# Kernel optimization log

Measured on AMD Instinct MI355X. Metric: run time of the kernel, lower is better.

The kernel has to match this reference:

```python
"""Hybrid bidirectional encoder layer with parallel head groups (Hymba-style).

One combined input projection feeds three token-mixer head groups that all read the
same RMS-normalised input:
  A: grouped-query attention, per-head RMS-normalised q/k, 2-D axial rotary positions
     over the token grid, dense bidirectional, swept in 128-query blocks;
  B: LongNet-style dilated sliding-window attention, 3 head groups with (window, dilation)
     = (128,1), (512,4), (2048,16), keys gathered by stride, T5 relative-position bias,
     group outputs weighted by their softmax denominators;
  M: cross-attention into 256 memory tokens.
Each group output is RMS-normalised, concatenated, and sent through one output
projection; sandwich RMSNorm around the mixer and around a squared-ReLU MLP.

Inputs:  x_prompt (BATCH, SEQ, D_MODEL), x_sample (DEC_BATCH, DEC_SEQ, D_MODEL),
         mem_prompt (BATCH, 256, D_MODEL), mem_sample (DEC_BATCH, 256, D_MODEL), weights.
Outputs: (y_prompt (BATCH, SEQ, D_MODEL), y_sample (DEC_BATCH, DEC_SEQ, D_MODEL)).
"""
import math
import jax, jax.numpy as jnp
from jax import lax
import numpy as np


D_MODEL = 2048
BATCH = 4
SEQ = 2048
DEPTH = 1
DEC_BATCH = 16
DEC_SEQ = 2048

HEAD_DIM = 128
N_HEADS_A = 6
N_KV_A = 2
GQA_GROUP = N_HEADS_A // N_KV_A
DIL_PAIRS = ((128, 1), (512, 4), (2048, 16))
N_DIL = len(DIL_PAIRS)
HEADS_PER_DIL = 2
N_HEADS_B = N_DIL * HEADS_PER_DIL
N_HEADS_M = 4
N_MEM = 256
WIDTH_A = N_HEADS_A * HEAD_DIM
WIDTH_B = N_HEADS_B * HEAD_DIM
WIDTH_M = N_HEADS_M * HEAD_DIM
MIX_WIDTH = WIDTH_A + WIDTH_B + WIDTH_M
IN_SIZES = (WIDTH_A, N_KV_A * HEAD_DIM, N_KV_A * HEAD_DIM, WIDTH_B, WIDTH_B, WIDTH_B, WIDTH_M)
IN_COLS = sum(IN_SIZES)
IN_SPLITS = tuple(int(c) for c in np.cumsum(IN_SIZES)[:-1])
D_FF = 4 * D_MODEL
GRID_W = 64
ROPE_THETA = 10000.0
ROPE_AXIS_DIM = HEAD_DIM // 2
ROPE_PAIRS = ROPE_AXIS_DIM // 2
NUM_BUCKETS = 32
MAX_DISTANCE = 1024
Q_BLOCK = 128
EPS = 1e-6
NEG_INF = -1e30
ATTN_SCALE = HEAD_DIM ** -0.5


def rms_norm(x, g):
    xf = x.astype(jnp.float32)
    y = xf * lax.rsqrt(jnp.mean(jnp.square(xf), axis=-1, keepdims=True) + EPS)
    return (y * g.astype(jnp.float32)).astype(x.dtype)


def t5_bucket(rel):
    """Bidirectional T5 bucket of rel = key_pos - query_pos (int32)."""
    nb = NUM_BUCKETS // 2
    max_exact = nb // 2
    base = jnp.where(rel > 0, nb, 0)
    n = jnp.abs(rel)
    nf = jnp.maximum(n, 1).astype(jnp.float32)
    large = max_exact + (jnp.log(nf / max_exact) / math.log(MAX_DISTANCE / max_exact)
                         * (nb - max_exact)).astype(jnp.int32)
    large = jnp.minimum(large, nb - 1)
    return base + jnp.where(n < max_exact, n, large)


def axial_rope_tables(seq_len):
    rows = seq_len // GRID_W
    row = jnp.repeat(jnp.arange(rows), GRID_W).astype(jnp.float32)
    col = jnp.tile(jnp.arange(GRID_W), rows).astype(jnp.float32)
    inv = ROPE_THETA ** (-(2.0 * jnp.arange(ROPE_PAIRS, dtype=jnp.float32)) / ROPE_AXIS_DIM)
    ang_r = (row[:, None] * inv)[:, None, :]
    ang_c = (col[:, None] * inv)[:, None, :]
    return jnp.cos(ang_r), jnp.sin(ang_r), jnp.cos(ang_c), jnp.sin(ang_c)


def _rotate(a, cos, sin):
    a1, a2 = a[..., :ROPE_PAIRS], a[..., ROPE_PAIRS:]
    return jnp.concatenate([a1 * cos - a2 * sin, a2 * cos + a1 * sin], axis=-1)


def apply_axial_rope(x, cos_r, sin_r, cos_c, sin_c):
    xf = x.astype(jnp.float32)
    xr = _rotate(xf[..., :ROPE_AXIS_DIM], cos_r, sin_r)
    xc = _rotate(xf[..., ROPE_AXIS_DIM:], cos_c, sin_c)
    return jnp.concatenate([xr, xc], axis=-1).astype(x.dtype)


def gqa_attention(q, k, v):
    B, S = q.shape[0], q.shape[1]
    nblk = S // Q_BLOCK
    qg = q.reshape(B, nblk, Q_BLOCK, N_KV_A, GQA_GROUP, HEAD_DIM).transpose(1, 0, 2, 3, 4, 5)

    def block(qi):
        s = jnp.einsum("bqkgd,bskd->bkgqs", qi, k).astype(jnp.float32) * ATTN_SCALE
        p = jax.nn.softmax(s, axis=-1).astype(v.dtype)
        return jnp.einsum("bkgqs,bskd->bqkgd", p, v)

    o = lax.map(block, qg)
    return o.transpose(1, 0, 2, 3, 4, 5).reshape(B, S, WIDTH_A)


def dilated_group(q, k, v, bias_tab, window, dil):
    """Bidirectional dilated sliding-window attention for one (window, dilation) group.

    q/k/v: (B, S, H, D). Query t attends to t + j*dil for |j| <= window // (2*dil).
    Positions are gathered by stride into dil residue subsequences, where the pattern is a
    dense band of half-width n_side, evaluated in banded blocks of n_side queries.
    Returns output (B, S, H, D) and log softmax denominator (B, S, H).
    """
    B, S, H, Dh = q.shape
    n_side = window // (2 * dil)
    band = n_side
    L = S // dil
    Lp = -(-L // band) * band
    nb = Lp // band

    def to_sub(x):
        x = x.reshape(B, L, dil, H, Dh).transpose(0, 2, 1, 3, 4)
        return jnp.pad(x, ((0, 0), (0, 0), (0, Lp - L), (0, 0), (0, 0)))

    def to_band(x):
        xp = jnp.pad(x, ((0, 0), (0, 0), (band, band), (0, 0), (0, 0)))
        xp = xp.reshape(B, dil, nb + 2, band, H, Dh)
        return jnp.concatenate([xp[:, :, :-2], xp[:, :, 1:-1], xp[:, :, 2:]], axis=3)

    qs = to_sub(q).reshape(B, dil, nb, band, H, Dh)
    kb = to_band(to_sub(k))
    vb = to_band(to_sub(v))

    i = jnp.arange(band)
    j = jnp.arange(3 * band)
    rel = j[None, :] - band - i[:, None]
    key_m = jnp.arange(nb)[:, None, None] * band - band + j[None, None, :]
    valid = (jnp.abs(rel) <= n_side)[None] & (key_m >= 0) & (key_m < L)
    bias = bias_tab[t5_bucket(rel * dil)].astype(jnp.float32).transpose(2, 0, 1)

    s = jnp.einsum("bcnqhd,bcnkhd->bcnhqk", qs, kb).astype(jnp.float32) * ATTN_SCALE
    s = jnp.where(valid[None, None, :, None], s + bias[None, None, None], NEG_INF)
    lse = jax.nn.logsumexp(s, axis=-1)
    p = jnp.exp(s - lse[..., None]).astype(v.dtype)
    o = jnp.einsum("bcnhqk,bcnkhd->bcnqhd", p, vb)
    o = o.reshape(B, dil, Lp, H, Dh)[:, :, :L].transpose(0, 2, 1, 3, 4).reshape(B, S, H, Dh)
    lse = lse.transpose(0, 1, 2, 4, 3).reshape(B, dil, Lp, H)[:, :, :L]
    lse = lse.transpose(0, 2, 1, 3).reshape(B, S, H)
    return o, lse


def dilated_attention(q, k, v, rel_bias):
    B, S = q.shape[0], q.shape[1]
    shp = (B, S, N_DIL, HEADS_PER_DIL, HEAD_DIM)
    q, k, v = q.reshape(shp), k.reshape(shp), v.reshape(shp)
    tab = rel_bias.reshape(NUM_BUCKETS, N_DIL, HEADS_PER_DIL)
    outs, lses = [], []
    for g, (window, dil) in enumerate(DIL_PAIRS):
        o, lse = dilated_group(q[:, :, g], k[:, :, g], v[:, :, g], tab[:, g], window, dil)
        outs.append(o)
        lses.append(lse)
    alpha = jax.nn.softmax(jnp.stack(lses), axis=0)
    o = alpha[..., None] * jnp.stack(outs).astype(jnp.float32)
    return o.transpose(1, 2, 0, 3, 4).reshape(B, S, WIDTH_B).astype(q.dtype)


def memory_attention(q, mem, mem_norm, w_mem_kv):
    B, S = q.shape[0], q.shape[1]
    q = q.reshape(B, S, N_HEADS_M, HEAD_DIM)
    kv = (rms_norm(mem, mem_norm) @ w_mem_kv).reshape(B, mem.shape[1], 2, N_HEADS_M, HEAD_DIM)
    s = jnp.einsum("bshd,bmhd->bhsm", q, kv[:, :, 0]).astype(jnp.float32) * ATTN_SCALE
    p = jax.nn.softmax(s, axis=-1).astype(q.dtype)
    return jnp.einsum("bhsm,bmhd->bshd", p, kv[:, :, 1]).reshape(B, S, WIDTH_M)


def encoder_layer(x, mem, rel_bias, pre_mix_norm, w_in, q_norm_a, k_norm_a, mem_norm,
                  w_mem_kv, out_norm_a, out_norm_b, out_norm_m, w_out, post_mix_norm,
                  pre_ffn_norm, w_up, w_down, post_ffn_norm):
    B, S, _ = x.shape
    h = rms_norm(x, pre_mix_norm)
    qa, ka, va, qb, kb, vb, qm = jnp.split(h @ w_in, IN_SPLITS, axis=-1)

    cos_r, sin_r, cos_c, sin_c = axial_rope_tables(S)
    qa = apply_axial_rope(rms_norm(qa.reshape(B, S, N_HEADS_A, HEAD_DIM), q_norm_a), cos_r, sin_r, cos_c, sin_c)
    ka = apply_axial_rope(rms_norm(ka.reshape(B, S, N_KV_A, HEAD_DIM), k_norm_a), cos_r, sin_r, cos_c, sin_c)
    o_a = gqa_attention(qa, ka, va.reshape(B, S, N_KV_A, HEAD_DIM))

    o_b = dilated_attention(qb, kb, vb, rel_bias)

    o_m = memory_attention(qm, mem, mem_norm, w_mem_kv)

    mix = jnp.concatenate([rms_norm(o_a, out_norm_a), rms_norm(o_b, out_norm_b),
                           rms_norm(o_m, out_norm_m)], axis=-1)
    x = x + rms_norm(mix @ w_out, post_mix_norm)

    h = rms_norm(x, pre_ffn_norm)
    u = jnp.square(jax.nn.relu(h @ w_up))
    return x + rms_norm(u @ w_down, post_ffn_norm)


def setup_inputs(seed: int = 0) -> dict:
    key = jax.random.key(seed)
    ks = jax.random.split(key, 24)

    def nrm(k, shape, scale):
        return jax.random.normal(k, shape, jnp.float32) * scale

    def gain(k, shape):
        return 1.0 + 0.02 * jax.random.normal(k, shape, jnp.float32)

    return {
        "x_prompt": nrm(ks[0], (BATCH, SEQ, D_MODEL), 1.0),
        "x_sample": nrm(ks[1], (DEC_BATCH, DEC_SEQ, D_MODEL), 1.0),
        "mem_prompt": nrm(ks[2], (BATCH, N_MEM, D_MODEL), 1.0),
        "mem_sample": nrm(ks[3], (DEC_BATCH, N_MEM, D_MODEL), 1.0),
        "rel_bias": nrm(ks[4], (NUM_BUCKETS, N_HEADS_B), 0.5),
        "pre_mix_norm": gain(ks[5], (DEPTH, D_MODEL)),
        "w_in": nrm(ks[6], (DEPTH, D_MODEL, IN_COLS), D_MODEL ** -0.5),
        "q_norm_a": gain(ks[7], (DEPTH, HEAD_DIM)),
        "k_norm_a": gain(ks[8], (DEPTH, HEAD_DIM)),
        "mem_norm": gain(ks[9], (DEPTH, D_MODEL)),
        "w_mem_kv": nrm(ks[10], (DEPTH, D_MODEL, 2 * WIDTH_M), D_MODEL ** -0.5),
        "out_norm_a": gain(ks[11], (DEPTH, WIDTH_A)),
        "out_norm_b": gain(ks[12], (DEPTH, WIDTH_B)),
        "out_norm_m": gain(ks[13], (DEPTH, WIDTH_M)),
        "w_out": nrm(ks[14], (DEPTH, MIX_WIDTH, D_MODEL), MIX_WIDTH ** -0.5),
        "post_mix_norm": gain(ks[15], (DEPTH, D_MODEL)),
        "pre_ffn_norm": gain(ks[16], (DEPTH, D_MODEL)),
        "w_up": nrm(ks[17], (DEPTH, D_MODEL, D_FF), D_MODEL ** -0.5),
        "w_down": nrm(ks[18], (DEPTH, D_FF, D_MODEL), D_FF ** -0.5),
        "post_ffn_norm": gain(ks[19], (DEPTH, D_MODEL)),
    }


def reference(x_prompt, x_sample, mem_prompt, mem_sample, rel_bias, pre_mix_norm, w_in,
              q_norm_a, k_norm_a, mem_norm, w_mem_kv, out_norm_a, out_norm_b, out_norm_m,
              w_out, post_mix_norm, pre_ffn_norm, w_up, w_down, post_ffn_norm):
    def trunk(x, mem):
        for l in range(DEPTH):
            x = encoder_layer(x, mem, rel_bias, pre_mix_norm[l], w_in[l], q_norm_a[l],
                              k_norm_a[l], mem_norm[l], w_mem_kv[l], out_norm_a[l],
                              out_norm_b[l], out_norm_m[l], w_out[l], post_mix_norm[l],
                              pre_ffn_norm[l], w_up[l], w_down[l], post_ffn_norm[l])
        return x

    y_prompt = trunk(x_prompt, mem_prompt)
    y_sample = trunk(x_sample, mem_sample)
    return (y_prompt, y_sample)
```

## Files before the change

kernel.hip:

```cpp
#include <hip/hip_runtime.h>
#include <hip/hip_cooperative_groups.h>
#include <cstdio>
#include <cstdint>
namespace cg = cooperative_groups;
#ifndef REP_GEMM
#define REP_GEMM 1
#endif
#ifndef REP_ATTN
#define REP_ATTN 1
#endif
#ifndef REP_ROW
#define REP_ROW 1
#endif
namespace pg8 {
#define PG8_LAS __attribute__((address_space(3)))
typedef unsigned short bf16_t;
typedef short bf16x8 __attribute__((ext_vector_type(8)));
typedef float f32x4 __attribute__((ext_vector_type(4)));
typedef unsigned u32x4 __attribute__((ext_vector_type(4)));
constexpr int BM = 256, BK = 64, HALF = 128, HTB = HALF * BK * 2  , STAGE_BYTES = 8 * HTB, NXCD = 8, WGM = 8;

__host__ __device__ __forceinline__ int lds_byte(int r, int c) { const int st = (r >> 4) * 2 + (c >> 5), rr = r & 15, cc = c & 31, ob = rr * 64 + cc * 2; return st * 1024 + (ob ^ (((ob >> 9) & 1) << 5)); }
__host__ __device__ __forceinline__ void stage_rc(int b, int& R, int& C) { const int st = b / 1024, sb = b % 1024, swz = sb ^ (((sb >> 9) & 1) << 5); R = (st >> 1) * 16 + swz / 64; C = (st & 1) * 32 + (swz % 64) / 2; }
__host__ __device__ __forceinline__ int perm32(int rho) { const int n = rho >> 4, i = rho & 15; return 8 * (i >> 2) + 4 * n + (i & 3); }
// ... 2 lines not shown
struct Gemm { const bf16_t* A; const bf16_t* Bt; int M, N, K; };

struct StaticOrder {
    int nM, nN, nwg, G, c;
    __host__ __device__ void init(int M, int N, int G_, int c_) { nM = M / BM; nN = N / BM; nwg = nM * nN; G = G_; c = c_; }
    __host__ __device__ bool next(int i, Unit& u) const {
#if REP_GEMM > 1
        { const int per = nwg / G; if (i >= per * REP_GEMM) return false; i = i % per; }
#endif
        const long L = (long)i * G + c; if (L >= nwg) return false;
        int wgid = (int)L; { const int q = nwg / NXCD, r = nwg % NXCD, xcd = wgid % NXCD, off = wgid / NXCD; wgid = (xcd < r ? xcd * (q + 1) : r * (q + 1) + (xcd - r) * q) + off; }
        const int nig = WGM * nN, gid = wgid / nig, fm = gid * WGM, gsz = (nM - fm) < WGM ? (nM - fm) : WGM;
        u.pm = fm + ((wgid % nig) % gsz); u.pn = (wgid % nig) / gsz; return true;
    }
    __device__ __forceinline__ void a_ready(const Unit&) const {}
    __device__ __forceinline__ void done(const Unit&) const {}
};

__device__ __forceinline__ unsigned cvt_pk_bf16(float lo, float hi) { unsigned r; asm volatile("v_cvt_pk_bf16_f32 %0, %1, %2" : "=v"(r) : "v"(lo), "v"(hi)); return r; }
typedef float f32x2 __attribute__((ext_vector_type(2)));
template <int ACT, bool MEMSPLIT> struct EpiOut {
    static constexpr bool PERM = true, AFTER_DRAIN = false;
    static constexpr int SPLIT_PM = 160, SPLIT_PN = 16;
    bf16_t* O; int ldc; bf16_t* O2; int ldc2;
    __device__ __forceinline__ void operator()(const f32x4 (&acc)[2][2][4][2], const Unit& u, int wr, int wc, int fr, int fq) const {
        int row0 = u.pm * BM + wr * 64 + fr; int colt = u.pn * BM; bf16_t* base = O; int ld = ldc;
        if (MEMSPLIT) { if (u.pm >= SPLIT_PM) { base = O2; ld = ldc2; row0 -= SPLIT_PM * BM; colt -= SPLIT_PN * BM; } }
        const int col0 = colt + wc * 32 + 8 * fq;
#pragma unroll
        for (int ai = 0; ai < 2; ++ai)
#pragma unroll
            for (int m = 0; m < 4; ++m) { bf16_t* rowp = base + (size_t)(row0 + ai * HALF + m * 16) * ld + col0;
#pragma unroll
                for (int bj = 0; bj < 2; ++bj) { f32x4 v0 = acc[ai][bj][m][0], v1 = acc[ai][bj][m][1];
                    if (ACT == 2) {
#pragma unroll
                        for (int e = 0; e < 4; ++e) { const float a = fmaxf(v0[e], 0.f), b = fmaxf(v1[e], 0.f); v0[e] = a * a; v1[e] = b * b; } }
                    u32x4 w; w.x = cvt_pk_bf16(v0[0], v0[1]); w.y = cvt_pk_bf16(v0[2], v0[3]); w.z = cvt_pk_bf16(v1[0], v1[1]); w.w = cvt_pk_bf16(v1[2], v1[3]);
                    *(u32x4*)(rowp + bj * HALF) = w; } }
    }
};
struct OrderWithMem {
    StaticOrder so; int nextra;
    __host__ __device__ bool next(int i, Unit& u) const {
#if REP_GEMM > 1
        const int per = so.nwg / so.G; if (i < per * REP_GEMM) return so.next(i, u);
        const long L = (long)(i - per * (REP_GEMM - 1)) * so.G + so.c;
#else
        const long L = (long)i * so.G + so.c; if (L < so.nwg) return so.next(i, u);
#endif
        const int e = (int)(L - so.nwg); if (e >= nextra) return false;
        u.pm = 160 + e % 20; u.pn = 16 + e / 20; return true;
    }
    __device__ __forceinline__ void a_ready(const Unit&) const {}
    __device__ __forceinline__ void done(const Unit&) const {}
};

template <class Epi, class Sched, bool ALIGN_EPI = false, bool SP2 = false>
__device__ __forceinline__ void gemm_phase(PG8_LAS unsigned char* lds, const Gemm g, const Sched& S, const Epi& E) {
    const int tid = threadIdx.x, wid = __builtin_amdgcn_readfirstlane(tid >> 6), lane = tid & 63, wr = wid >> 2, wc = wid & 3, fr = lane & 15, fq = lane >> 4;
    const int K = g.K, nt = K / BK;
    unsigned voffA[2], voffB[2];
#pragma unroll
    for (int i = 0; i < 2; ++i) { int R, C; stage_rc(tid * 16 + i * 8192, R, C); const int Rb = Epi::PERM ? ((R & ~31) + perm32(R & 31)) : R;
        voffA[i] = (unsigned)(R * K + C) * 2u; voffB[i] = (unsigned)(Rb * K + C) * 2u; }
    const size_t kstep = (size_t)(BK * 2);
    const size_t hstep = (size_t)HALF * K * 2;
    const size_t tstep = 2 * hstep;
    const unsigned ldsw = (unsigned)wid * 1024u;
    const int aoff = lds_byte(wr * 64 + fr, fq * 8), boff = lds_byte(wc * 32 + fr, fq * 8);
#define PG8_SA(b, h) (((b) * 2 + (h)) * HTB)
#define PG8_SB(b, h) ((4 + (b) * 2 + (h)) * HTB)
#define PG8_STAGE(bufoff, gbase, voff) do { _Pragma("unroll") for (int _i = 0; _i < 2; ++_i) \
        __builtin_amdgcn_global_load_lds((const unsigned*)((const char*)(gbase) + (voff)[_i]), (PG8_LAS unsigned*)(lds + (bufoff) + ldsw + _i * 8192), 16, 0, 0); } while (0)
#define PG8_LDA(dst, b, h) do { _Pragma("unroll") for (int m = 0; m < 4; ++m) _Pragma("unroll") for (int k = 0; k < 2; ++k) dst[m][k] = *(const PG8_LAS bf16x8*)(lds + PG8_SA(b, h) + aoff + m * 2048 + k * 1024); } while (0)
#define PG8_LDB(dst, b, h) do { _Pragma("unroll") for (int n = 0; n < 2; ++n) _Pragma("unroll") for (int k = 0; k < 2; ++k) dst[n][k] = *(const PG8_LAS bf16x8*)(lds + PG8_SB(b, h) + boff + n * 2048 + k * 1024); } while (0)
#define PG8_MMA(ai, bj, At, Bt) do { __builtin_amdgcn_s_setprio(1); _Pragma("unroll") for (int m = 0; m < 4; ++m) _Pragma("unroll") for (int n = 0; n < 2; ++n) _Pragma("unroll") for (int k = 0; k < 2; ++k) \
        acc[ai][bj][m][n] = __builtin_amdgcn_mfma_f32_16x16x32_bf16(Bt[n][k], At[m][k], acc[ai][bj][m][n], 0, 0, 0); __builtin_amdgcn_s_setprio(0); } while (0)
#define PG8_WAIT_V(n) asm volatile("s_waitcnt vmcnt(" #n ")" ::: "memory")
#define PG8_WAIT_L(n) asm volatile("s_waitcnt lgkmcnt(" #n ")" ::: "memory")
#define PG8_BAR __builtin_amdgcn_s_barrier()
#define PG8_SCHED __builtin_amdgcn_sched_barrier(0)
    Unit cur, nxt; int ui = 0;
    if (!S.next(0, cur)) return;
    f32x4 acc[2][2][4][2];
#pragma unroll
    for (int a = 0; a < 2; ++a)
#pragma unroll
        for (int b = 0; b < 2; ++b)
#pragma unroll
            for (int m = 0; m < 4; ++m)
#pragma unroll
                for (int n = 0; n < 2; ++n) acc[a][b][m][n] = (f32x4){0.f, 0.f, 0.f, 0.f};
    bf16x8 At[4][2], B0[2][2], B1[2][2];
    const char* cA = (const char*)g.A + (size_t)cur.pm * tstep; const char* cB = (const char*)g.Bt + (size_t)cur.pn * tstep;
    S.a_ready(cur);
    if constexpr (SP2) {
        PG8_STAGE(PG8_SB(0, 0), cB, voffB); PG8_STAGE(PG8_SB(0, 1), cB + hstep, voffB); PG8_STAGE(PG8_SA(0, 0), cA, voffA); PG8_STAGE(PG8_SA(0, 1), cA + hstep, voffA);
        if (wr == 1) PG8_BAR;
        PG8_WAIT_V(2); PG8_BAR;
        PG8_STAGE(PG8_SB(1, 0), cB + kstep, voffB); PG8_STAGE(PG8_SA(1, 0), cA + kstep, voffA); PG8_STAGE(PG8_SB(1, 1), cB + hstep + kstep, voffB);
        PG8_WAIT_V(6); PG8_BAR;
    } else {
        PG8_STAGE(PG8_SB(0, 0), cB, voffB); PG8_STAGE(PG8_SA(0, 0), cA, voffA); PG8_STAGE(PG8_SB(0, 1), cB + hstep, voffB); PG8_STAGE(PG8_SA(0, 1), cA + hstep, voffA);
        if (wr == 1) PG8_BAR;
        PG8_WAIT_V(4); PG8_BAR;
// ... 217 lines not shown
  pv_d0(o, vb0, pa0, pa1, pa2, pa3); MASK(pB0, pB1, NT - 1); partialSM(pB0, pB1, m_reg, mnB, alB);
  __syncthreads(); RESC(alB);
  finishSM(pB0, pB1, alB, l_reg, pa0, pa1, pa2, pa3); SBAR();
  pv_d0(o, vb0 + (int)SHM_V, pa0, pa1, pa2, pa3);
  if (hi == 0) li_l[r32] = l_reg; asm volatile("s_waitcnt lgkmcnt(0)" ::: "memory");
  float rli[16];
#pragma unroll
  for (int r = 0; r < 16; ++r) rli[r] = __builtin_amdgcn_rcpf(li_l[crow(r, hi)]);
#pragma unroll
  for (int r = 0; r < 16; ++r) { const int qo = wid * QBLK + crow(r, hi);
    long ot = qo; if (MODE == 1) ot = two ? ((qo & 127) * dil + (qo >> 7)) : qo * dil;
    bf16* Ow = Oh + ot * LDO + r32;
#pragma unroll
    for (int d0 = 0; d0 < 4; ++d0) Ow[d0 * 32] = f2bf(o[d0][r] * rli[r]); }
  if (MODE == 1) { if (hi == 0) lse_o[(long)qt * 6] = m_reg * SCALE + logf(l_reg); }
#undef KTOK0
#undef KPOS0
#undef SLOAD
#undef SWRITE
#undef SWAIT
#undef RESC
#undef MASK
}

__device__ __forceinline__ void attn_unit_band(const bf16* __restrict__ Qh, const bf16* __restrict__ Kh, const bf16* __restrict__ Vh, bf16* __restrict__ Oh,
                                               float* __restrict__ lse_o, const int ldk, const int NT, const int dil, const int two, const int m0, const int ms,
                                               const float* __restrict__ bias_g, char* lds) {
  constexpr int LDQ = 4096, LDO = 2048;
  const int tid = threadIdx.x, wid = tid >> 6, lane = tid & 63, r32 = lane & 31, hi = lane >> 5;
  bf16* V_lds = (bf16*)lds; bf16* K_lds = (bf16*)(lds + 2 * SHM_V);
  float* ws = (float*)(lds + 2 * SHM_V + 2 * SHM_K) + wid * 64; float* li_l = ws; float* al_l = ws + 32;
  float* biasL = (float*)(lds + 2 * SHM_V + 2 * SHM_K + NW * 64 * 4);
  float m_reg = MINIT, l_reg = 0; f32x16 o[4] = {}; bf16x8 qr[8];
  const int qi = wid * QBLK + r32;
  const int qt = two ? ((qi & 127) * dil + (qi >> 7)) : qi * dil, qpos = two ? ((qi & 127) + 4096 * (qi >> 7)) : (m0 + qi);
  const bf16* Qw = Qh + (long)qt * LDQ + hi * 8;
#pragma unroll
  for (int d0 = 0; d0 < 8; ++d0) qr[d0] = *reinterpret_cast<const bf16x8*>(Qw + d0 * 16);
  if (tid < 129) {
    const int rel = (tid - 64) * dil, n = rel < 0 ? -rel : rel; const float nf = (float)(n > 1 ? n : 1);
    int large = 8 + (int)(logf(nf * 0.125f) / 4.852030263919617f * 8.0f); large = large < 15 ? large : 15;
    const int bucket = (rel > 0 ? 16 : 0) + (n < 8 ? n : large);
    biasL[tid] = bias_g[bucket * 6] * (1.0f / SCALE);
  }
  const int sr = tid >> 4, sc = (tid & 15) * 8, vst0 = v_st(sr, sc), vst1 = v_st(32 + sr, sc);
  const int vb0 = (int)(uintptr_t)V_lds + v_rd_base(lane);
  const unsigned lo0 = (unsigned)(sr * dil * ldk + sc), lo1 = lo0 + (unsigned)(32 * dil * ldk);
  bf16x8 vs0, vs1, ks0, ks1;
#define KTOK0(j) (two ? ((64 * ((j) & 1)) * dil + ((j) >> 1)) : (ms + 64 * (j)) * dil)
#define KPOS0(j) (two ? (64 * ((j) & 1) + 4096 * ((j) >> 1)) : (ms + 64 * (j)))
#define SLOAD(j) do { const long tb_ = (long)__builtin_amdgcn_readfirstlane(KTOK0(j)) * ldk; const bf16* kt_ = Kh + tb_; const bf16* vt_ = Vh + tb_; \
    vs0 = *reinterpret_cast<const bf16x8*>(vt_ + lo0); vs1 = *reinterpret_cast<const bf16x8*>(vt_ + lo1); \
    ks0 = *reinterpret_cast<const bf16x8*>(kt_ + lo0); ks1 = *reinterpret_cast<const bf16x8*>(kt_ + lo1); } while (0)
  SLOAD(0);
  for (int j = 0; j < NT; ++j) {
    asm volatile("s_waitcnt vmcnt(0)" ::: "memory");
    __syncthreads();
    *(bf16x8*)((char*)V_lds + vst0) = vs0; *(bf16x8*)((char*)V_lds + vst1) = vs1;
    *(bf16x8*)((char*)K_lds + KSWZ(sr, sc * 2)) = ks0; *(bf16x8*)((char*)K_lds + KSWZ(32 + sr, sc * 2)) = ks1;
    __syncthreads();
    if (j + 1 < NT) SLOAD(j + 1);
    f32x16 p0, p1; float mn, al; bf16x8 pa0, pa1, pa2, pa3;
    SBAR(); qkt(p0, p1, K_lds, qr, r32, hi);
    band_mask(p0, p1, KPOS0(j) - qpos + 64, hi, biasL);
    partialSM(p0, p1, m_reg, mn, al);
    if (__any(al < 1.f)) { if (hi == 0) al_l[r32] = al; asm volatile("s_waitcnt lgkmcnt(0)" ::: "memory");
#pragma unroll
      for (int d = 0; d < 4; ++d)
#pragma unroll
        for (int r = 0; r < 16; ++r) o[d][r] *= al_l[crow(r, hi)]; }
    finishSM(p0, p1, al, l_reg, pa0, pa1, pa2, pa3); SBAR();
    pv_d0(o, vb0, pa0, pa1, pa2, pa3);
  }
  if (hi == 0) li_l[r32] = l_reg; asm volatile("s_waitcnt lgkmcnt(0)" ::: "memory");
  float rli[16];
#pragma unroll
  for (int r = 0; r < 16; ++r) rli[r] = __builtin_amdgcn_rcpf(li_l[crow(r, hi)]);
#pragma unroll
  for (int r = 0; r < 16; ++r) { const int qo = wid * QBLK + crow(r, hi);
    const long ot = two ? ((qo & 127) * dil + (qo >> 7)) : qo * dil;
    bf16* Ow = Oh + ot * LDO + r32;
#pragma unroll
    for (int d0 = 0; d0 < 4; ++d0) Ow[d0 * 32] = f2bf(o[d0][r] * rli[r]); }
  if (hi == 0) lse_o[(long)qt * 6] = m_reg * SCALE + logf(l_reg);
#undef KTOK0
#undef KPOS0
#undef SLOAD
}
#undef KSWZ
#undef SBAR
}
#define LAS __attribute__((address_space(3)))
#define XB_TMO      128
#define XB_XCNT(j)  (256  + 64 * (j))
#define XB_XSUB(j)  (1280 + 64 * (j))
#define XB_XGEN(j)  (2304 + 64 * (j))
#define XB_TOP      3328
#define XB_TOPGEN   3392
#define XCD_BAR_WORDS 3456
#define XB_SPIN_CAP (1u << 18)

__device__ __forceinline__ unsigned xb_ld(unsigned* p)              { return __hip_atomic_load(p, __ATOMIC_RELAXED, __HIP_MEMORY_SCOPE_AGENT); }
__device__ __forceinline__ unsigned xb_add(unsigned* p, unsigned v) { return __hip_atomic_fetch_add(p, v, __ATOMIC_RELAXED, __HIP_MEMORY_SCOPE_AGENT); }
__device__ __forceinline__ unsigned xb_xcc_id() { return (unsigned)__builtin_amdgcn_s_getreg((3 << 11) | 20) & 0xFu; }
#define XB_SPIN(cond, bar) do { unsigned _sp = 0; while (cond) { __builtin_amdgcn_s_sleep(1); \
    if ((++_sp & 255u) == 0u) { if (xb_ld(&(bar)[XB_TMO])) break; if (_sp > XB_SPIN_CAP) { atomicAdd(&(bar)[XB_TMO], 1u); break; } } } } while (0)

struct XcdBarrier {
    unsigned* bar; unsigned x;
    volatile LAS unsigned* st;
};

__device__ __forceinline__ XcdBarrier xcd_barrier_post(unsigned* bar, volatile LAS unsigned* st) {
    XcdBarrier b; b.bar = bar; b.x = xb_xcc_id(); b.st = st;
// ... 57 lines not shown

constexpr size_t MiB = 1u << 20;
constexpr size_t WS_ROPE = 1 * MiB;
constexpr size_t WS_WIN = 2 * MiB, WS_WMEM = 18 * MiB;
constexpr size_t WS_WOUT = 22 * MiB, WS_WUP = 30 * MiB, WS_WDOWN = 62 * MiB;
constexpr size_t WS_LSE = 94 * MiB;
constexpr size_t WS_KVM = 96 * MiB;
constexpr size_t WS_H = 112 * MiB, WS_MEMN = 272 * MiB;
constexpr size_t WS_U = 296 * MiB;
constexpr size_t WS_END = WS_U + (size_t)TOK * DFF * 2;
static_assert(WS_WMEM == WS_WIN + (size_t)INC * DM * 2 && WS_MEMN == WS_H + (size_t)TOK * DM * 2, "contiguous operands");
static_assert(WS_LSE + (size_t)TOK * 6 * 4 <= WS_KVM && WS_KVM + (size_t)MEMROWS * MEMKV * 2 <= WS_H && WS_MEMN + (size_t)MEMROWS * DM * 2 <= WS_U, "ws map");

constexpr int RING_BYTES = 131072;
constexpr int LDS_BYTES = 147456;
static_assert(att::SHM_ATTN <= RING_BYTES && pg8::STAGE_BYTES <= RING_BYTES, "LDS map");

__device__ __forceinline__ float wave_sum(float v) {
#pragma unroll
    for (int o = 1; o < 64; o <<= 1) v += __shfl_xor(v, o);
    return v;
}
__device__ __forceinline__ unsigned f2bf(float f) { unsigned u = __builtin_bit_cast(unsigned, f); return (u + 0x7fffu + ((u >> 16) & 1u)) >> 16; }
__device__ __forceinline__ unsigned pk2(float lo, float hi) { return f2bf(lo) | (f2bf(hi) << 16); }
__device__ __forceinline__ float bflo(unsigned w) { return __uint_as_float(w << 16); }
__device__ __forceinline__ float bfhi(unsigned w) { return __uint_as_float(w & 0xffff0000u); }
__device__ __forceinline__ u32x4 pack8(const f32x4 a, const f32x4 b) { u32x4 o; o.x = pk2(a.x, a.y); o.y = pk2(a.z, a.w); o.z = pk2(b.x, b.y); o.w = pk2(b.z, b.w); return o; }
__device__ __forceinline__ void unpack8(const u32x4 w, f32x4& a, f32x4& b) { a = (f32x4){bflo(w.x), bfhi(w.x), bflo(w.y), bfhi(w.y)}; b = (f32x4){bflo(w.z), bfhi(w.z), bflo(w.w), bfhi(w.w)}; }
__device__ __forceinline__ float sumsq4(const f32x4 a) { return (a.x * a.x + a.y * a.y) + (a.z * a.z + a.w * a.w); }

__device__ __forceinline__ void p0_transpose_item(const float* __restrict__ W, int K, int N, bf16* __restrict__ WT, LAS float* scr, int item, int lane) {
    const int nblk = N / 32, kb = item / nblk, nb = item % nblk, k0 = 64 * kb, n0 = 32 * nb;
#pragma unroll 8
    for (int i = 0; i < 32; ++i) { const int kk = 2 * i + (lane >> 5); scr[kk * 33 + (lane & 31)] = W[(size_t)(k0 + kk) * N + n0 + (lane & 31)]; }
    asm volatile("s_waitcnt lgkmcnt(0)" ::: "memory");
    const int c = lane & 7;
#pragma unroll
    for (int j = 0; j < 4; ++j) { const int n = (lane >> 3) + 8 * j; const LAS float* s = scr + (8 * c) * 33 + n;
        u32x4 o; o.x = pk2(s[0 * 33], s[1 * 33]); o.y = pk2(s[2 * 33], s[3 * 33]); o.z = pk2(s[4 * 33], s[5 * 33]); o.w = pk2(s[6 * 33], s[7 * 33]);
        *(u32x4*)(WT + (size_t)(n0 + n) * K + k0 + 8 * c) = o; }
    asm volatile("s_waitcnt lgkmcnt(0)" ::: "memory");
}

__device__ __forceinline__ void rms_row_to_bf16(const float* __restrict__ src, const float* __restrict__ g, bf16* __restrict__ dst, int lane) {
    f32x4 v[4][2]; float ss = 0.f;
#pragma unroll
    for (int j = 0; j < 4; ++j) { const float* p = src + 8 * (lane + 64 * j); v[j][0] = *(const f32x4*)p; v[j][1] = *(const f32x4*)(p + 4); ss += sumsq4(v[j][0]) + sumsq4(v[j][1]); }
    const float rstd = 1.0f / sqrtf(wave_sum(ss) * (1.0f / DM) + EPS);
#pragma unroll
    for (int j = 0; j < 4; ++j) { const int c = 8 * (lane + 64 * j); const f32x4 g0 = *(const f32x4*)(g + c), g1 = *(const f32x4*)(g + c + 4);
        *(u32x4*)(dst + c) = pack8(v[j][0] * rstd * g0, v[j][1] * rstd * g1); }
}

struct Args { const float* in[20]; float* out; unsigned char* ws; int ph_lo, ph_hi; };
constexpr int N_PHASES = 10;

__global__ void __launch_bounds__(NWAVES * 64, 2) mk_fwd(Args args) {
    extern __shared__ __attribute__((aligned(16))) unsigned char lds[];
    cg::grid_group grid = cg::this_grid();
    const int tid = threadIdx.x, lane = tid & 63, wave = __builtin_amdgcn_readfirstlane(tid >> 6);
    const int G = gridDim.x, bid = blockIdx.x;
    const int gw = bid * NWAVES + wave, NGW = G * NWAVES;
    unsigned char* ws = args.ws;
    const float* x_p = args.in[0]; const float* x_s = args.in[1]; const float* mem_p = args.in[2]; const float* mem_s = args.in[3];
    const float* rel_bias = args.in[4]; const float* g_premix = args.in[5]; const float* w_in = args.in[6]; const float* g_qn = args.in[7]; const float* g_kn = args.in[8];
    const float* g_mem = args.in[9]; const float* w_mem = args.in[10]; const float* g_oa = args.in[11]; const float* g_ob = args.in[12]; const float* g_om = args.in[13];
    const float* w_out = args.in[14]; const float* g_postmix = args.in[15]; const float* g_preffn = args.in[16]; const float* w_up = args.in[17]; const float* w_down = args.in[18];
    const float* g_postffn = args.in[19];
    float* out = args.out;
    f32x2* ROPE = (f32x2*)(ws + WS_ROPE);
    bf16* WIN = (bf16*)(ws + WS_WIN); bf16* WMEM = (bf16*)(ws + WS_WMEM); bf16* WOUT = (bf16*)(ws + WS_WOUT); bf16* WUP = (bf16*)(ws + WS_WUP); bf16* WDOWN = (bf16*)(ws + WS_WDOWN);
    float* LSE = (float*)(ws + WS_LSE); bf16* KVM = (bf16*)(ws + WS_KVM); bf16* H = (bf16*)(ws + WS_H); bf16* U = (bf16*)(ws + WS_U);
    bf16* QKV = U; bf16* Y3 = U; bf16* MIX = H; bf16* H2 = H; bf16* Y5 = H;
    LAS unsigned char* ldsl = (LAS unsigned char*)lds;
    const int lo = args.ph_lo, hi = args.ph_hi;
    volatile LAS unsigned* MISC = (volatile LAS unsigned*)(ldsl + RING_BYTES);
    if (tid < 64) MISC[tid] = 0u;
    __syncthreads();
    XcdBarrier xbar; xbar.bar = (unsigned*)ws; xbar.x = 0; xbar.st = MISC + 8;
    if (hi - lo > 1) xbar = xcd_barrier_post((unsigned*)ws, MISC + 8);
#define IN(k) (lo <= (k) && (k) < hi)
#ifndef REP_SYNC
#define REP_SYNC 1
#endif
#define SEAM(k) do { if (IN(k) && IN((k) + 1)) { for (int s_ = 0; s_ < REP_SYNC; ++s_) { if ((k) == 0) grid.sync(); else xcd_barrier(xbar); } } } while (0)
#define XROW(m) ((m) < TOK_P ? x_p + (size_t)(m) * DM : x_s + (size_t)((m) - TOK_P) * DM)

    if (IN(0)) {
        LAS float* scr = (LAS float*)(ldsl + wave * 16384);
        constexpr int I_IN = (DM / 64) * (INC / 32), I_MEM = (DM / 64) * (MEMKV / 32), I_OUT = (DM / 64) * (DM / 32), I_UP = (DM / 64) * (DFF / 32), I_DN = (DFF / 64) * (DM / 32);
        constexpr int NITEMS = I_IN + I_MEM + I_OUT + I_UP + I_DN;
        for (int it = gw; it < NITEMS; it += NGW) {
            int r = it;
            if (r < I_IN) { p0_transpose_item(w_in, DM, INC, WIN, scr, r, lane); continue; } r -= I_IN;
            if (r < I_MEM) { p0_transpose_item(w_mem, DM, MEMKV, WMEM, scr, r, lane); continue; } r -= I_MEM;
            if (r < I_OUT) { p0_transpose_item(w_out, DM, DM, WOUT, scr, r, lane); continue; } r -= I_OUT;
            if (r < I_UP) { p0_transpose_item(w_up, DM, DFF, WUP, scr, r, lane); continue; } r -= I_UP;
            p0_transpose_item(w_down, DFF, DM, WDOWN, scr, r, lane);
        }
        { const int gt = bid * (NWAVES * 64) + tid; if (gt < 64 * 32) { const int pos = gt >> 5, j = gt & 31; const float inv = powf(10000.0f, -(2.0f * (float)j) / 64.0f); const float ang = (float)pos * inv;
            ROPE[gt] = (f32x2){cosf(ang), sinf(ang)}; } }
        for (int m = gw; m < TOK + MEMROWS; m += NGW) {
            const float* src; const float* g = g_premix;
            if (m < TOK) src = XROW(m);
            else { const int mm = m - TOK; g = g_mem; src = mm < NB_P * NMEM ? mem_p + (size_t)mm * DM : mem_s + (size_t)(mm - NB_P * NMEM) * DM; }
            rms_row_to_bf16(src, g, H + (size_t)m * DM, lane);
        }
    }
    SEAM(0);

    if (IN(1)) {
        pg8::Gemm g{H, WIN, TOK + MEMROWS, INC + MEMKV, DM}; pg8::OrderWithMem S; S.so.init(TOK, INC, G, bid); S.nextra = (MEMROWS / 256) * (MEMKV / 256);
        pg8::EpiOut<0, true> E{QKV, INC, KVM, MEMKV};
        pg8::gemm_phase<pg8::EpiOut<0, true>, pg8::OrderWithMem, true, true>(ldsl, g, S, E);
    }
    SEAM(1);

    if (IN(2)) {
        const int half = lane >> 5, j = lane & 31;
        const float gq1 = g_qn[64 * half + j], gq2 = g_qn[64 * half + j + 32], gk1 = g_kn[64 * half + j], gk2 = g_kn[64 * half + j + 32];
        for (int t = gw; t < TOK; t += NGW) {
            const int s = t & (SEQ - 1); const int pos = half ? (s & 63) : (s >> 6);
            const f32x2 cs = ROPE[pos * 32 + j];
            bf16* row = QKV + (size_t)t * INC + 64 * half + j;
#pragma unroll
            for (int h8 = 0; h8 < 8; ++h8) {
                const float x1 = bflo((unsigned)row[h8 * 128]), x2 = bflo((unsigned)row[h8 * 128 + 32]);
                const float rstd = 1.0f / sqrtf(wave_sum(x1 * x1 + x2 * x2) * (1.0f / 128.0f) + EPS);
                const float a1 = x1 * rstd * (h8 < 6 ? gq1 : gk1), a2 = x2 * rstd * (h8 < 6 ? gq2 : gk2);
                row[h8 * 128] = (bf16)f2bf(a1 * cs.x - a2 * cs.y); row[h8 * 128 + 32] = (bf16)f2bf(a2 * cs.x + a1 * cs.y);
            }
        }
    }
    SEAM(2);

    if (IN(3)) {
        constexpr int NA = NBATCH * 6 * 8, NBU = NBATCH * 6 * 8, NMU = NBATCH * 4 * 8;
        for (int uu = bid; uu < NA * REP_ATTN; uu += G) { const int u = uu % NA;
            const int qb = u & 7, hq = (u >> 3) % 6, b = u / 48; const size_t r0 = (size_t)b * SEQ;
            att::attn_unit<0>(QKV + (r0 + qb * 256) * INC + C_QA + hq * 128, QKV + r0 * INC + C_KA + (hq / 3) * 128, QKV + r0 * INC + C_VA + (hq / 3) * 128,
                              MIX + (r0 + qb * 256) * DM + hq * 128, nullptr, INC, SEQ / 64, 1, 0, 0, 0, nullptr, (char*)lds);
        }
        __syncthreads();
        for (int vv = (bid + 64) % G; vv < NBU * REP_ATTN; vv += G) { const int v = vv % NBU;
            const int chunk = v & 7, head = (v >> 3) % 6, b = v / 48, gi = head >> 1; const size_t r0 = (size_t)b * SEQ;
            int dil, two, m0, ms, c, NT;
            if (gi == 0) { dil = 1; two = 0; c = 0; m0 = 256 * chunk; NT = 6; ms = min(max(m0 - 64, 0), SEQ - 384); }
            else if (gi == 1) { dil = 4; two = 0; c = chunk >> 1; m0 = 256 * (chunk & 1); NT = 6; ms = min(max(m0 - 64, 0), SEQ / 4 - 384); }
            else { dil = 16; two = 1; c = 2 * chunk; m0 = 0; ms = 0; NT = 4; }
            const size_t rq = r0 + c + (size_t)m0 * dil, rk = r0 + c;
            att::attn_unit_band(QKV + rq * INC + C_QB + head * 128, QKV + rk * INC + C_KB + head * 128, QKV + rk * INC + C_VB + head * 128,
                                MIX + rq * DM + 768 + head * 128, LSE + rq * 6 + head, INC, NT, dil, two, m0, ms, rel_bias + head, (char*)lds);
        }
        __syncthreads();
        for (int vv = (bid + 128) % G; vv < NMU * REP_ATTN; vv += G) { const int v = vv % NMU;
            const int qb = v & 7, hm = (v >> 3) & 3, b = v >> 5; const size_t r0 = (size_t)b * SEQ;
            att::attn_unit<0>(QKV + (r0 + qb * 256) * INC + C_QM + hm * 128, KVM + (size_t)b * NMEM * MEMKV + hm * 128, KVM + (size_t)b * NMEM * MEMKV + 512 + hm * 128,
                              MIX + (r0 + qb * 256) * DM + 1536 + hm * 128, nullptr, MEMKV, NMEM / 64, 1, 0, 0, 0, nullptr, (char*)lds);
        }
    }
    SEAM(3);

    if (IN(4)) {
        for (int t = gw; t < TOK; t += NGW) {
            bf16* row = MIX + (size_t)t * DM; const float* ls = LSE + (size_t)t * 6;
            float al[6];
            { float l[6];
#pragma unroll
              for (int i = 0; i < 6; ++i) l[i] = ls[i];
#pragma unroll
              for (int hp = 0; hp < 2; ++hp) { const float mx = fmaxf(fmaxf(l[hp], l[2 + hp]), l[4 + hp]);
                const float e0 = __expf(l[hp] - mx), e1 = __expf(l[2 + hp] - mx), e2 = __expf(l[4 + hp] - mx), inv = 1.0f / (e0 + e1 + e2);
                al[hp] = e0 * inv; al[2 + hp] = e1 * inv; al[4 + hp] = e2 * inv; } }
            f32x4 v[4][2]; float ssA = 0.f, ssB = 0.f, ssM = 0.f;
#pragma unroll
            for (int j = 0; j < 4; ++j) { const int c = 8 * (lane + 64 * j); unpack8(*(const u32x4*)(row + c), v[j][0], v[j][1]);
                const int seg = c < 768 ? 0 : (c < 1536 ? 1 : 2);
                if (seg == 1) { const int hb = (c - 768) >> 7; float a = al[0];
#pragma unroll
                    for (int i = 1; i < 6; ++i) a = (hb == i) ? al[i] : a;
                    v[j][0] = v[j][0] * a; v[j][1] = v[j][1] * a; }
                const float q = sumsq4(v[j][0]) + sumsq4(v[j][1]);
                ssA += seg == 0 ? q : 0.f; ssB += seg == 1 ? q : 0.f; ssM += seg == 2 ? q : 0.f; }
            const float rA = 1.0f / sqrtf(wave_sum(ssA) * (1.0f / 768.0f) + EPS), rB = 1.0f / sqrtf(wave_sum(ssB) * (1.0f / 768.0f) + EPS), rM = 1.0f / sqrtf(wave_sum(ssM) * (1.0f / 512.0f) + EPS);
#pragma unroll
            for (int j = 0; j < 4; ++j) { const int c = 8 * (lane + 64 * j); const int seg = c < 768 ? 0 : (c < 1536 ? 1 : 2);
                const float* gp = seg == 0 ? g_oa + c : (seg == 1 ? g_ob + (c - 768) : g_om + (c - 1536)); const float r = seg == 0 ? rA : (seg == 1 ? rB : rM);
                const f32x4 g0 = *(const f32x4*)gp, g1 = *(const f32x4*)(gp + 4);
                *(u32x4*)(row + c) = pack8(v[j][0] * r * g0, v[j][1] * r * g1); }
        }
    }
    SEAM(4);

    if (IN(5)) {
        pg8::Gemm g{MIX, WOUT, TOK, DM, DM}; pg8::StaticOrder S; S.init(TOK, DM, G, bid);
        pg8::EpiOut<0, false> E{Y3, DM, nullptr, 0};
        pg8::gemm_phase<pg8::EpiOut<0, false>, pg8::StaticOrder, true, true>(ldsl, g, S, E);
    }
    SEAM(5);

    if (IN(6)) {
        for (int t = gw; t < TOK; t += NGW) {
            const float* xr = XROW(t); const bf16* yr = Y3 + (size_t)t * DM; float* orow = out + (size_t)t * DM;
            f32x4 v[4][2]; float ss = 0.f;
#pragma unroll
            for (int j = 0; j < 4; ++j) { const int c = 8 * (lane + 64 * j); unpack8(*(const u32x4*)(yr + c), v[j][0], v[j][1]); ss += sumsq4(v[j][0]) + sumsq4(v[j][1]); }
            const float r3 = 1.0f / sqrtf(wave_sum(ss) * (1.0f / DM) + EPS); float s1 = 0.f;
#pragma unroll
            for (int j = 0; j < 4; ++j) { const int c = 8 * (lane + 64 * j);
                const f32x4 g0 = *(const f32x4*)(g_postmix + c), g1 = *(const f32x4*)(g_postmix + c + 4), x0 = *(const f32x4*)(xr + c), x1 = *(const f32x4*)(xr + c + 4);
                v[j][0] = x0 + v[j][0] * r3 * g0; v[j][1] = x1 + v[j][1] * r3 * g1;
                *(f32x4*)(orow + c) = v[j][0]; *(f32x4*)(orow + c + 4) = v[j][1]; s1 += sumsq4(v[j][0]) + sumsq4(v[j][1]); }
            const float r1 = 1.0f / sqrtf(wave_sum(s1) * (1.0f / DM) + EPS);
#pragma unroll
            for (int j = 0; j < 4; ++j) { const int c = 8 * (lane + 64 * j); const f32x4 g0 = *(const f32x4*)(g_preffn + c), g1 = *(const f32x4*)(g_preffn + c + 4);
                *(u32x4*)(H2 + (size_t)t * DM + c) = pack8(v[j][0] * r1 * g0, v[j][1] * r1 * g1); }
        }
    }
    SEAM(6);

    if (IN(7)) {
        pg8::Gemm g{H2, WUP, TOK, DFF, DM}; pg8::StaticOrder S; S.init(TOK, DFF, G, bid);
        pg8::EpiOut<2, false> E{U, DFF, nullptr, 0};
        pg8::gemm_phase<pg8::EpiOut<2, false>, pg8::StaticOrder, true, true>(ldsl, g, S, E);
    }
    SEAM(7);

    if (IN(8)) {
        pg8::Gemm g{U, WDOWN, TOK, DM, DFF}; pg8::StaticOrder S; S.init(TOK, DM, G, bid);
        pg8::EpiOut<0, false> E{Y5, DM, nullptr, 0};
        pg8::gemm_phase<pg8::EpiOut<0, false>, pg8::StaticOrder, true, true>(ldsl, g, S, E);
    }
    SEAM(8);

    if (IN(9)) {
        for (int t = gw; t < TOK; t += NGW) {
            const bf16* yr = Y5 + (size_t)t * DM; float* orow = out + (size_t)t * DM;
            f32x4 v[4][2]; float ss = 0.f;
#pragma unroll
            for (int j = 0; j < 4; ++j) { const int c = 8 * (lane + 64 * j); unpack8(*(const u32x4*)(yr + c), v[j][0], v[j][1]); ss += sumsq4(v[j][0]) + sumsq4(v[j][1]); }
            const float r5 = 1.0f / sqrtf(wave_sum(ss) * (1.0f / DM) + EPS);
#pragma unroll
            for (int j = 0; j < 4; ++j) { const int c = 8 * (lane + 64 * j);
                const f32x4 g0 = *(const f32x4*)(g_postffn + c), g1 = *(const f32x4*)(g_postffn + c + 4), x0 = *(const f32x4*)(orow + c), x1 = *(const f32x4*)(orow + c + 4);
                *(f32x4*)(orow + c) = x0 + v[j][0] * r5 * g0; *(f32x4*)(orow + c + 4) = x1 + v[j][1] * r5 * g1; }
        }
    }
#undef IN
#undef SEAM
#undef XROW
}

#ifndef MK_N_LAUNCHES
#define MK_N_LAUNCHES 1
#endif
extern "C" void kernel_launch(void* const* d_in, const int* in_sizes, int n_in, void* d_out, int out_size, void* d_ws, size_t ws_size, hipStream_t stream) {
    static int grid = 0;
    if (grid == 0) {
        if (n_in != 20 || in_sizes[0] != TOK_P * DM || in_sizes[1] != (TOK - TOK_P) * DM || out_size != TOK * DM || ws_size < WS_END) {
            fprintf(stderr, "kernel_launch: shape mismatch: n_in %d in0 %d in1 %d out %d ws %zu (need %zu); nothing launched\n", n_in, n_in > 0 ? in_sizes[0] : -1, n_in > 1 ? in_sizes[1] : -1, out_size, ws_size, (size_t)WS_END);
            grid = -1; return; }
        int dev = 0, cus = 0, per_cu = 0;
        if (hipGetDevice(&dev) != hipSuccess || hipDeviceGetAttribute(&cus, hipDeviceAttributeMultiprocessorCount, dev) != hipSuccess) { fprintf(stderr, "kernel_launch: device query failed\n"); grid = -1; return; }
        if (hipFuncSetAttribute((const void*)mk_fwd, hipFuncAttributeMaxDynamicSharedMemorySize, LDS_BYTES) != hipSuccess) { fprintf(stderr, "kernel_launch: hipFuncSetAttribute failed\n"); grid = -1; return; }
        if (hipOccupancyMaxActiveBlocksPerMultiprocessor(&per_cu, (const void*)mk_fwd, NWAVES * 64, LDS_BYTES) != hipSuccess || per_cu < 1) { fprintf(stderr, "kernel_launch: occupancy query says %d\n", per_cu); per_cu = 1; }
        (void)hipGetLastError();
        grid = cus * per_cu;
    }
    if (grid < 0) return;
    if (hipMemsetAsync(d_ws, 0, 16384, stream) != hipSuccess) { fprintf(stderr, "kernel_launch: memset failed\n"); return; }
    Args a{};
    for (int i = 0; i < 20; ++i) a.in[i] = (const float*)d_in[i];
    a.out = (float*)d_out; a.ws = (unsigned char*)d_ws;
#if MK_N_LAUNCHES == 1
    a.ph_lo = 0; a.ph_hi = N_PHASES;
    void* kargs[] = {&a};
    const hipError_t e = hipLaunchCooperativeKernel((const void*)mk_fwd, dim3(grid), dim3(NWAVES * 64), kargs, LDS_BYTES, stream);
    if (e != hipSuccess) fprintf(stderr, "kernel_launch: cooperative launch failed: %s (grid %d)\n", hipGetErrorString(e), grid);
#else
    for (int p = 0; p < N_PHASES; ++p) { a.ph_lo = p; a.ph_hi = p + 1; hipLaunchKernelGGL(mk_fwd, dim3(grid), dim3(NWAVES * 64), LDS_BYTES, stream, a); }
#endif
}
```

Before: 4.146 ms.

## Move memory KV GEMM into attention phase, hand-deal attention units, skip masked tiles

Removes the memory-KV projection tiles from the input GEMM phase and runs them on the last blocks of the attention phase. Completion is published through an atomic counter that the memory cross-attention waits on. On a 256-block grid, attention units are dealt by hand so each block gets a balanced mix of dense, dilated and memory work. Dilated-window key tiles that lie fully outside a wave's band are skipped. Input pointers are staged through LDS and made wave-uniform to cut register pressure. The risks are spin-wait stalls and load imbalance when the grid is not 256 blocks.

```diff
diff --git a/kernel.hip b/kernel.hip
--- a/kernel.hip
+++ b/kernel.hip
@@ -78,6 +78,13 @@
         const int e = (int)(L - so.nwg); if (e >= nextra) return false;
         u.pm = 160 + e % 20; u.pn = 16 + e / 20; return true;
     }
+    __device__ __forceinline__ void a_ready(const Unit&) const {}
+    __device__ __forceinline__ void done(const Unit&) const {}
+};
+
+struct ExtraOnly {
+    int e0, step, n;
+    __host__ __device__ bool next(int i, Unit& u) const { const int e = e0 + i * step; if (e >= n) return false; u.pm = 160 + e % 20; u.pn = 16 + e / 20; return true; }
     __device__ __forceinline__ void a_ready(const Unit&) const {}
     __device__ __forceinline__ void done(const Unit&) const {}
 };
@@ -401,6 +408,7 @@
 #define SLOAD(j) do { const long tb_ = (long)__builtin_amdgcn_readfirstlane(KTOK0(j)) * ldk; const bf16* kt_ = Kh + tb_; const bf16* vt_ = Vh + tb_; \
     vs0 = *reinterpret_cast<const bf16x8*>(vt_ + lo0); vs1 = *reinterpret_cast<const bf16x8*>(vt_ + lo1); \
     ks0 = *reinterpret_cast<const bf16x8*>(kt_ + lo0); ks1 = *reinterpret_cast<const bf16x8*>(kt_ + lo1); } while (0)
+  const int qw0_ = wid * QBLK, qlo_w = __builtin_amdgcn_readfirstlane(two ? ((qw0_ & 127) + 4096 * (qw0_ >> 7)) : (m0 + qw0_)), qhi_w = qlo_w + 31;
   SLOAD(0);
   for (int j = 0; j < NT; ++j) {
     asm volatile("s_waitcnt vmcnt(0)" ::: "memory");
@@ -409,6 +417,8 @@
     *(bf16x8*)((char*)K_lds + KSWZ(sr, sc * 2)) = ks0; *(bf16x8*)((char*)K_lds + KSWZ(32 + sr, sc * 2)) = ks1;
     __syncthreads();
     if (j + 1 < NT) SLOAD(j + 1);
+    const int kp0_ = KPOS0(j);
+    if (kp0_ > qhi_w + 64 || kp0_ + 63 < qlo_w - 64) continue;
     f32x16 p0, p1; float mn, al; bf16x8 pa0, pa1, pa2, pa3;
     SBAR(); qkt(p0, p1, K_lds, qr, r32, hi);
     band_mask(p0, p1, KPOS0(j) - qpos + 64, hi, biasL);
@@ -572,6 +582,8 @@
         *(u32x4*)(dst + c) = pack8(v[j][0] * rstd * g0, v[j][1] * rstd * g1); }
 }
 
+__device__ __forceinline__ unsigned long long ld_ptr(volatile LAS unsigned long long* PT, int k) { const unsigned long long v = PT[k];
+    const unsigned lo = __builtin_amdgcn_readfirstlane((unsigned)v), hi = __builtin_amdgcn_readfirstlane((unsigned)(v >> 32)); return ((unsigned long long)hi << 32) | lo; }
 struct Args { const float* in[20]; float* out; unsigned char* ws; int ph_lo, ph_hi; };
 constexpr int N_PHASES = 10;
 
@@ -582,11 +594,6 @@
     const int G = gridDim.x, bid = blockIdx.x;
     const int gw = bid * NWAVES + wave, NGW = G * NWAVES;
     unsigned char* ws = args.ws;
-    const float* x_p = args.in[0]; const float* x_s = args.in[1]; const float* mem_p = args.in[2]; const float* mem_s = args.in[3];
-    const float* rel_bias = args.in[4]; const float* g_premix = args.in[5]; const float* w_in = args.in[6]; const float* g_qn = args.in[7]; const float* g_kn = args.in[8];
-    const float* g_mem = args.in[9]; const float* w_mem = args.in[10]; const float* g_oa = args.in[11]; const float* g_ob = args.in[12]; const float* g_om = args.in[13];
-    const float* w_out = args.in[14]; const float* g_postmix = args.in[15]; const float* g_preffn = args.in[16]; const float* w_up = args.in[17]; const float* w_down = args.in[18];
-    const float* g_postffn = args.in[19];
     float* out = args.out;
     f32x2* ROPE = (f32x2*)(ws + WS_ROPE);
     bf16* WIN = (bf16*)(ws + WS_WIN); bf16* WMEM = (bf16*)(ws + WS_WMEM); bf16* WOUT = (bf16*)(ws + WS_WOUT); bf16* WUP = (bf16*)(ws + WS_WUP); bf16* WDOWN = (bf16*)(ws + WS_WDOWN);
@@ -596,7 +603,15 @@
     const int lo = args.ph_lo, hi = args.ph_hi;
     volatile LAS unsigned* MISC = (volatile LAS unsigned*)(ldsl + RING_BYTES);
     if (tid < 64) MISC[tid] = 0u;
+    volatile LAS unsigned long long* PT = (volatile LAS unsigned long long*)(ldsl + RING_BYTES + 512);
+    if (tid == 0) {
+        PT[0] = (unsigned long long)args.in[0]; PT[1] = (unsigned long long)args.in[1]; PT[2] = (unsigned long long)args.in[2]; PT[3] = (unsigned long long)args.in[3]; PT[4] = (unsigned long long)args.in[4];
+        PT[5] = (unsigned long long)args.in[5]; PT[6] = (unsigned long long)args.in[6]; PT[7] = (unsigned long long)args.in[7]; PT[8] = (unsigned long long)args.in[8]; PT[9] = (unsigned long long)args.in[9];
+        PT[10] = (unsigned long long)args.in[10]; PT[11] = (unsigned long long)args.in[11]; PT[12] = (unsigned long long)args.in[12]; PT[13] = (unsigned long long)args.in[13]; PT[14] = (unsigned long long)args.in[14];
+        PT[15] = (unsigned long long)args.in[15]; PT[16] = (unsigned long long)args.in[16]; PT[17] = (unsigned long long)args.in[17]; PT[18] = (unsigned long long)args.in[18]; PT[19] = (unsigned long long)args.in[19];
+    }
     __syncthreads();
+#define INP(k) ((const float*)ld_ptr(PT, (k)))
     XcdBarrier xbar; xbar.bar = (unsigned*)ws; xbar.x = 0; xbar.st = MISC + 8;
     if (hi - lo > 1) xbar = xcd_barrier_post((unsigned*)ws, MISC + 8);
 #define IN(k) (lo <= (k) && (k) < hi)
@@ -607,6 +622,8 @@
 #define XROW(m) ((m) < TOK_P ? x_p + (size_t)(m) * DM : x_s + (size_t)((m) - TOK_P) * DM)
 
     if (IN(0)) {
+        const float* x_p = INP(0); const float* x_s = INP(1); const float* mem_p = INP(2); const float* mem_s = INP(3); const float* g_premix = INP(5); const float* w_in = INP(6);
+        const float* g_mem = INP(9); const float* w_mem = INP(10); const float* w_out = INP(14); const float* w_up = INP(17); const float* w_down = INP(18);
         LAS float* scr = (LAS float*)(ldsl + wave * 16384);
         constexpr int I_IN = (DM / 64) * (INC / 32), I_MEM = (DM / 64) * (MEMKV / 32), I_OUT = (DM / 64) * (DM / 32), I_UP = (DM / 64) * (DFF / 32), I_DN = (DFF / 64) * (DM / 32);
         constexpr int NITEMS = I_IN + I_MEM + I_OUT + I_UP + I_DN;
@@ -630,13 +647,14 @@
     SEAM(0);
 
     if (IN(1)) {
-        pg8::Gemm g{H, WIN, TOK + MEMROWS, INC + MEMKV, DM}; pg8::OrderWithMem S; S.so.init(TOK, INC, G, bid); S.nextra = (MEMROWS / 256) * (MEMKV / 256);
-        pg8::EpiOut<0, true> E{QKV, INC, KVM, MEMKV};
-        pg8::gemm_phase<pg8::EpiOut<0, true>, pg8::OrderWithMem, true, true>(ldsl, g, S, E);
+        pg8::Gemm g{H, WIN, TOK, INC, DM}; pg8::StaticOrder S; S.init(TOK, INC, G, bid);
+        pg8::EpiOut<0, false> E{QKV, INC, nullptr, 0};
+        pg8::gemm_phase<pg8::EpiOut<0, false>, pg8::StaticOrder, true, true>(ldsl, g, S, E);
     }
     SEAM(1);
 
     if (IN(2)) {
+        const float* g_qn = INP(7); const float* g_kn = INP(8);
         const int half = lane >> 5, j = lane & 31;
         const float gq1 = g_qn[64 * half + j], gq2 = g_qn[64 * half + j + 32], gk1 = g_kn[64 * half + j], gk2 = g_kn[64 * half + j + 32];
         for (int t = gw; t < TOK; t += NGW) {
@@ -655,14 +673,33 @@
     SEAM(2);
 
     if (IN(3)) {
-        constexpr int NA = NBATCH * 6 * 8, NBU = NBATCH * 6 * 8, NMU = NBATCH * 4 * 8;
-        for (int uu = bid; uu < NA * REP_ATTN; uu += G) { const int u = uu % NA;
+        const float* rel_bias = INP(4);
+        constexpr int NA = NBATCH * 6 * 8, NBU = NBATCH * 6 * 8, NMU = NBATCH * 4 * 8, NMEMU = (MEMROWS / 256) * (MEMKV / 256);
+        unsigned* ctl = (unsigned*)ws;
+        unsigned* qA = ctl + 4096, * qB = ctl + 4096 + 64, * qM = ctl + 4096 + 128, * kvm_rdy = ctl + 4096 + 192;
+        volatile LAS unsigned* qslot = MISC + 16;
+        { const int nG = G < NMEMU ? G : NMEMU;
+          if (bid >= G - nG) {
+            pg8::Gemm g{H, WIN, TOK + MEMROWS, INC + MEMKV, DM}; pg8::ExtraOnly S; S.e0 = bid - (G - nG); S.step = nG; S.n = NMEMU;
+            pg8::EpiOut<0, true> E{QKV, INC, KVM, MEMKV};
+            pg8::gemm_phase<pg8::EpiOut<0, true>, pg8::ExtraOnly, true, true>(ldsl, g, S, E);
+            if (tid == 0) { unsigned mine = 0; for (int e = S.e0; e < NMEMU; e += nG) ++mine;
+                __builtin_amdgcn_fence(__ATOMIC_RELEASE, "agent"); asm volatile("s_waitcnt vmcnt(0)" ::: "memory");
+                __hip_atomic_fetch_add(kvm_rdy, mine, __ATOMIC_RELAXED, __HIP_MEMORY_SCOPE_AGENT); }
+          } }
+        const bool deal = (G == 256);
+        const int cls = !deal ? 3 : (bid < 176 ? 0 : (bid < 192 ? 1 : 2));
+        const int nA_mine = !deal ? (NA - bid + G - 1) / G : (cls == 2 ? 3 : 4);
+        const int nS_mine = !deal ? (NBU + NMU - bid + G - 1) / G : (cls == 0 ? 6 : (cls == 1 ? 2 : 8));
+#define A_IDX(i) (!deal ? bid + (i) * G : (cls == 0 ? bid + 176 * (i) : ((i) < 3 ? 704 + (bid - 176) + 80 * (i) : 944 + (bid - 176))))
+#define S_IDX(i) (!deal ? bid + (i) * G : (cls == 0 ? bid + 176 * (i) : (cls == 1 ? 1056 + (bid - 176) + 16 * (i) : 1088 + (bid - 192) + 64 * (i))))
+        for (int i = 0; i < nA_mine * REP_ATTN; ++i) { const int u = A_IDX(i % nA_mine);
             const int qb = u & 7, hq = (u >> 3) % 6, b = u / 48; const size_t r0 = (size_t)b * SEQ;
             att::attn_unit<0>(QKV + (r0 + qb * 256) * INC + C_QA + hq * 128, QKV + r0 * INC + C_KA + (hq / 3) * 128, QKV + r0 * INC + C_VA + (hq / 3) * 128,
                               MIX + (r0 + qb * 256) * DM + hq * 128, nullptr, INC, SEQ / 64, 1, 0, 0, 0, nullptr, (char*)lds);
         }
         __syncthreads();
-        for (int vv = (bid + 64) % G; vv < NBU * REP_ATTN; vv += G) { const int v = vv % NBU;
+        for (int i = 0; i < nS_mine * REP_ATTN; ++i) { const int v = S_IDX(i % nS_mine); if (v >= NBU) continue;
             const int chunk = v & 7, head = (v >> 3) % 6, b = v / 48, gi = head >> 1; const size_t r0 = (size_t)b * SEQ;
             int dil, two, m0, ms, c, NT;
             if (gi == 0) { dil = 1; two = 0; c = 0; m0 = 256 * chunk; NT = 6; ms = min(max(m0 - 64, 0), SEQ - 384); }
@@ -673,15 +710,21 @@
                                 MIX + rq * DM + 768 + head * 128, LSE + rq * 6 + head, INC, NT, dil, two, m0, ms, rel_bias + head, (char*)lds);
         }
         __syncthreads();
-        for (int vv = (bid + 128) % G; vv < NMU * REP_ATTN; vv += G) { const int v = vv % NMU;
+        if (tid == 0) { unsigned sp = 0; while (__hip_atomic_load(kvm_rdy, __ATOMIC_RELAXED, __HIP_MEMORY_SCOPE_AGENT) < (unsigned)NMEMU) { __builtin_amdgcn_s_sleep(2); if (++sp > (1u << 22)) break; }
+            __builtin_amdgcn_fence(__ATOMIC_ACQUIRE, "agent"); asm volatile("s_waitcnt vmcnt(0)" ::: "memory"); }
+        __syncthreads();
+        for (int i = 0; i < nS_mine * REP_ATTN; ++i) { const int v = S_IDX(i % nS_mine) - NBU; if (v < 0) continue;
             const int qb = v & 7, hm = (v >> 3) & 3, b = v >> 5; const size_t r0 = (size_t)b * SEQ;
             att::attn_unit<0>(QKV + (r0 + qb * 256) * INC + C_QM + hm * 128, KVM + (size_t)b * NMEM * MEMKV + hm * 128, KVM + (size_t)b * NMEM * MEMKV + 512 + hm * 128,
                               MIX + (r0 + qb * 256) * DM + 1536 + hm * 128, nullptr, MEMKV, NMEM / 64, 1, 0, 0, 0, nullptr, (char*)lds);
         }
+#undef A_IDX
+#undef S_IDX
     }
     SEAM(3);
 
     if (IN(4)) {
+        const float* g_oa = INP(11); const float* g_ob = INP(12); const float* g_om = INP(13);
         for (int t = gw; t < TOK; t += NGW) {
             bf16* row = MIX + (size_t)t * DM; const float* ls = LSE + (size_t)t * 6;
             float al[6];
@@ -720,6 +763,7 @@
     SEAM(5);
 
     if (IN(6)) {
+        const float* x_p = INP(0); const float* x_s = INP(1); const float* g_postmix = INP(15); const float* g_preffn = INP(16);
         for (int t = gw; t < TOK; t += NGW) {
             const float* xr = XROW(t); const bf16* yr = Y3 + (size_t)t * DM; float* orow = out + (size_t)t * DM;
             f32x4 v[4][2]; float ss = 0.f;
@@ -754,6 +798,7 @@
     SEAM(8);
 
     if (IN(9)) {
+        const float* g_postffn = INP(19);
         for (int t = gw; t < TOK; t += NGW) {
             const bf16* yr = Y5 + (size_t)t * DM; float* orow = out + (size_t)t * DM;
             f32x4 v[4][2]; float ss = 0.f;
@@ -788,7 +833,7 @@
         grid = cus * per_cu;
     }
     if (grid < 0) return;
-    if (hipMemsetAsync(d_ws, 0, 16384, stream) != hipSuccess) { fprintf(stderr, "kernel_launch: memset failed\n"); return; }
+    if (hipMemsetAsync(d_ws, 0, 32768, stream) != hipSuccess) { fprintf(stderr, "kernel_launch: memset failed\n"); return; }
     Args a{};
     for (int i = 0; i < 20; ++i) a.in[i] = (const float*)d_in[i];
     a.out = (float*)d_out; a.ws = (unsigned char*)d_ws;
```

After: 4.096 ms. No clear change (-1.2%).
